# Performance work log

Hardware: AMD Instinct MI355X
Metric: run time of the kernel (lower is better)

## Reference

```python
import math
import jax, jax.numpy as jnp
from jax import lax
import numpy as np

D_MODEL = 1024
BATCH = 16
SEQ = 2048
DEPTH = 4
DEC_BATCH = 1
DEC_SEQ = 16384

EPS = 1e-6
N_EVEN = (DEPTH + 1) // 2
N_ODD = DEPTH // 2

A_HEADS = 8
A_KV_HEADS = 2
A_HEAD_DIM = 64
A_WINDOW = 128
A_BLOCK = 128
A_Q_DIM = A_HEADS * A_HEAD_DIM
A_KV_DIM = A_KV_HEADS * A_HEAD_DIM
T5_BUCKETS = 32
T5_MAX_DIST = 128

SSD_HEADS = 16
SSD_HEAD_DIM = 64
SSD_INNER = SSD_HEADS * SSD_HEAD_DIM
SSD_GROUPS = 2
SSD_STATE = 64
SSD_CONV = 5
SSD_CHUNK = 64
SSD_XBC = SSD_INNER + 2 * SSD_GROUPS * SSD_STATE

EV_SIZES = [A_Q_DIM, A_KV_DIM, A_KV_DIM, SSD_INNER, SSD_XBC, 2 * SSD_HEADS]
EV_IN = sum(EV_SIZES)
EV_SPLITS = np.cumsum(EV_SIZES)[:-1].tolist()
EV_MIX = A_Q_DIM + SSD_INNER
XBC_SPLITS = [SSD_INNER, SSD_INNER + SSD_GROUPS * SSD_STATE]

HG_HEADS = 8
HG_EXPAND = 128
HG_HEAD_V = D_MODEL // HG_HEADS
HG_FDIM = HG_HEADS * HG_EXPAND
HG_CHUNK = 32
OD_SIZES = [HG_FDIM, HG_FDIM, HG_FDIM, D_MODEL, D_MODEL]
OD_IN = sum(OD_SIZES)
OD_SPLITS = np.cumsum(OD_SIZES)[:-1].tolist()

D_FF = -(-8 * D_MODEL // (3 * 256)) * 256


def rmsnorm(x, w):
    xf = x.astype(jnp.float32)
    y = xf * lax.rsqrt(jnp.mean(xf * xf, axis=-1, keepdims=True) + EPS)
    return (y * w.astype(jnp.float32)).astype(x.dtype)


def _flip(t):
    return jnp.flip(t, axis=1)


def t5_bucket(rel):
    half = T5_BUCKETS // 2
    max_exact = half // 2
    n = np.abs(rel)
    large = max_exact + (np.log(np.maximum(n, 1) / max_exact)
                         / np.log(T5_MAX_DIST / max_exact) * (half - max_exact)).astype(np.int32)
    large = np.minimum(large, half - 1)
    return ((rel > 0).astype(np.int32) * half + np.where(n < max_exact, n, large)).astype(np.int32)


def windowed_gqa(q, k, v, sink, t5_bias):
    b, S = q.shape[:2]
    nb = S // A_BLOCK
    rep = A_HEADS // A_KV_HEADS
    pad = ((0, 0), (A_BLOCK, A_BLOCK), (0, 0), (0, 0))

    def bands(t):
        tb = jnp.pad(t, pad).reshape(b, nb + 2, A_BLOCK, A_KV_HEADS, A_HEAD_DIM)
        return jnp.concatenate([tb[:, :-2], tb[:, 1:-1], tb[:, 2:]], axis=2)

    kb, vb = bands(k), bands(v)
    qb = q.reshape(b, nb, A_BLOCK, A_KV_HEADS, rep, A_HEAD_DIM)
    s = jnp.einsum('bnqgrd,bnkgd->bngrqk', qb, kb,
                   preferred_element_type=jnp.float32) * (A_HEAD_DIM ** -0.5)
    qi = np.arange(A_BLOCK)[:, None]
    kj = np.arange(3 * A_BLOCK)[None, :] - A_BLOCK
    rel = kj - qi
    bias = jnp.transpose(t5_bias[t5_bucket(rel)], (2, 0, 1)).astype(jnp.float32)
    bias = bias.reshape(A_KV_HEADS, rep, A_BLOCK, 3 * A_BLOCK)
    kpos = np.arange(nb)[:, None, None] * A_BLOCK + kj[None]
    valid = (np.abs(rel)[None] <= A_WINDOW) & (kpos >= 0) & (kpos < S)
    s = jnp.where(valid[None, :, None, None], s + bias, -jnp.inf)
    sk = sink.astype(jnp.float32).reshape(1, 1, A_KV_HEADS, rep, 1, 1)
    m = jnp.maximum(jnp.max(s, axis=-1, keepdims=True), sk)
    p = jnp.exp(s - m)
    denom = jnp.sum(p, axis=-1, keepdims=True) + jnp.exp(sk - m)
    o = jnp.einsum('bngrqk,bnkgd->bnqgrd', (p / denom).astype(v.dtype), vb)
    return o.reshape(b, S, A_Q_DIM)


def dwconv_centred(x, w, bias):
    y = lax.conv_general_dilated(x, w[:, None, :].astype(x.dtype), window_strides=(1,),
                                 padding=((SSD_CONV // 2, SSD_CONV // 2),),
                                 dimension_numbers=('NWC', 'WIO', 'NWC'),
                                 feature_group_count=x.shape[-1])
    return y + bias.astype(x.dtype)


def ssd_scan(x, dt, a, bm, cm):
    b, S = x.shape[:2]
    L = SSD_CHUNK
    nc = S // L
    r = SSD_HEADS // SSD_GROUPS
    xc = (x.astype(jnp.float32) * dt[..., None]).reshape(b, nc, L, SSD_GROUPS, r, SSD_HEAD_DIM)
    cs = jnp.cumsum((dt * a).reshape(b, nc, L, SSD_GROUPS, r), axis=2)
    bc = bm.astype(jnp.float32).reshape(b, nc, L, SSD_GROUPS, SSD_STATE)
    cc = cm.astype(jnp.float32).reshape(b, nc, L, SSD_GROUPS, SSD_STATE)
    cst = jnp.moveaxis(cs, 2, -1)
    causal = np.tril(np.ones((L, L), dtype=bool))
    decay = jnp.exp(jnp.where(causal, cst[..., :, None] - cst[..., None, :], -jnp.inf))
    cb = jnp.einsum('bclgn,bcsgn->bcgls', cc, bc)
    y_diag = jnp.einsum('bcgrls,bcsgrp->bclgrp', cb[:, :, :, None] * decay, xc)
    xw = xc * jnp.exp(cs[:, :, -1:] - cs)[..., None]
    out_decay = jnp.exp(cs)
    chunk_decay = jnp.exp(cs[:, :, -1])

    def step(h, inp):
        b_c, x_c, c_c, od_c, dc = inp
        y = jnp.einsum('blgn,bgrpn->blgrp', c_c, h) * od_c[..., None]
        h = dc[..., None, None] * h + jnp.einsum('blgn,blgrp->bgrpn', b_c, x_c)
        return h, y

    h0 = jnp.zeros((b, SSD_GROUPS, r, SSD_HEAD_DIM, SSD_STATE), jnp.float32)
    seq = tuple(jnp.moveaxis(t, 1, 0) for t in (bc, xw, cc, out_decay, chunk_decay))
    _, y_off = lax.scan(step, h0, seq)
    y = y_diag + jnp.moveaxis(y_off, 0, 1)
    return y.reshape(b, S, SSD_HEADS, SSD_HEAD_DIM)


def ssd_mixer(z, xbc, dt_raw, conv_w, conv_b, a_log, dt_bias, d_skip, norm_w):
    b, S = z.shape[:2]
    xbc = jax.nn.silu(dwconv_centred(xbc, conv_w, conv_b))
    xs, bm, cm = jnp.split(xbc, XBC_SPLITS, axis=-1)
    xs = xs.reshape(b, S, SSD_HEADS, SSD_HEAD_DIM)
    bm = bm.reshape(b, S, SSD_GROUPS, SSD_STATE)
    cm = cm.reshape(b, S, SSD_GROUPS, SSD_STATE)
    dt = jax.nn.softplus(dt_raw.astype(jnp.float32).reshape(b, S, 2, SSD_HEADS)
                         + dt_bias.astype(jnp.float32))
    a = -jnp.exp(a_log.astype(jnp.float32))
    y = ssd_scan(xs, dt[:, :, 0], a[0], bm, cm)
    y = y + _flip(ssd_scan(_flip(xs), _flip(dt[:, :, 1]), a[1], _flip(bm), _flip(cm)))
    y = y + d_skip.astype(jnp.float32)[:, None] * xs.astype(jnp.float32)
    y = y.reshape(b, S, SSD_INNER) * jax.nn.silu(z.astype(jnp.float32))
    yg = y.reshape(b, S, SSD_GROUPS, SSD_INNER // SSD_GROUPS)
    yg = yg * lax.rsqrt(jnp.mean(yg * yg, axis=-1, keepdims=True) + EPS)
    return (yg.reshape(b, S, SSD_INNER) * norm_w.astype(jnp.float32)).astype(z.dtype)


def even_mixer(h, w_in, sink, t5_bias, conv_w, conv_b, a_log, dt_bias, d_skip, norm_w, w_out):
    b, S, _ = h.shape
    q, k, v, z, xbc, dt_raw = jnp.split(h @ w_in, EV_SPLITS, axis=-1)
    a_out = windowed_gqa(q.reshape(b, S, A_HEADS, A_HEAD_DIM),
                         k.reshape(b, S, A_KV_HEADS, A_HEAD_DIM),
                         v.reshape(b, S, A_KV_HEADS, A_HEAD_DIM), sink, t5_bias)
    b_out = ssd_mixer(z, xbc, dt_raw, conv_w, conv_b, a_log, dt_bias, d_skip, norm_w)
    return jnp.concatenate([a_out, b_out.astype(a_out.dtype)], axis=-1) @ w_out


def hgrn2_scan(q, k, v, logf):
    b, S = q.shape[:2]
    L = HG_CHUNK
    nc = S // L

    def chunks(t):
        return t.reshape(b, nc, L, *t.shape[2:])

    qc, kc, vc, gc = chunks(q), chunks(k), chunks(v), chunks(logf)
    G = jnp.cumsum(gc, axis=2)
    q_in = qc * jnp.exp(G)
    att = jnp.einsum('bclhk,bcshk->bchls', q_in, kc * jnp.exp(-G))
    att = jnp.where(np.tril(np.ones((L, L), dtype=bool)), att, 0.0)
    o_intra = jnp.einsum('bchls,bcshv->bclhv', att, vc)
    k_st = kc * jnp.exp(G[:, :, -1:] - G)
    chunk_decay = jnp.exp(G[:, :, -1])

    def step(st, inp):
        q_c, k_c, v_c, dc = inp
        o = jnp.einsum('blhk,bhkv->blhv', q_c, st)
        st = dc[..., None] * st + jnp.einsum('blhk,blhv->bhkv', k_c, v_c)
        return st, o

    s0 = jnp.zeros((b, HG_HEADS, HG_EXPAND, HG_HEAD_V), jnp.float32)
    seq = tuple(jnp.moveaxis(t, 1, 0) for t in (q_in, k_st, vc, chunk_decay))
    _, o_inter = lax.scan(step, s0, seq)
    return (o_intra + jnp.moveaxis(o_inter, 0, 1)).reshape(b, S, HG_HEADS, HG_HEAD_V)


def odd_mixer(h, w_in, lb, norm_w, w_out):
    b, S, _ = h.shape
    q, f_fwd, f_bwd, i, g = jnp.split(h @ w_in, OD_SPLITS, axis=-1)
    q = jax.nn.silu(q.astype(jnp.float32)).reshape(b, S, HG_HEADS, HG_EXPAND)
    i = i.astype(jnp.float32).reshape(b, S, HG_HEADS, HG_HEAD_V)
    lb = lb.reshape(HG_HEADS, HG_EXPAND)

    def gates(fraw):
        fr = fraw.astype(jnp.float32).reshape(b, S, HG_HEADS, HG_EXPAND)
        f = lb + (1.0 - lb) * jax.nn.sigmoid(fr)
        return (1.0 - lb) * jax.nn.sigmoid(-fr), jnp.log(f)

    k_f, lf_f = gates(f_fwd)
    k_b, lf_b = gates(f_bwd)
    o = hgrn2_scan(q, k_f, i, lf_f)
    o = o + _flip(hgrn2_scan(_flip(q), _flip(k_b), _flip(i), _flip(lf_b)))
    o = o * lax.rsqrt(jnp.mean(o * o, axis=-1, keepdims=True) + EPS) * norm_w.astype(jnp.float32)
    o = o.reshape(b, S, D_MODEL) * jax.nn.silu(g.astype(jnp.float32))
    return o.astype(h.dtype) @ w_out


def swiglu(h, wg, wu, wd):
    return (jax.nn.silu(h @ wg) * (h @ wu)) @ wd


def trunk(x, norm_gains, t5_bias, ev_w_in, attn_sink, ssd_conv_w, ssd_conv_b, ssd_a_log,
          ssd_dt_bias, ssd_d, ssd_norm_w, ev_w_out, od_w_in, hg_lower_bounds, hg_norm_w,
          od_w_out, ffn_w_gate, ffn_w_up, ffn_w_down):
    lb_soft = jax.nn.softmax(hg_lower_bounds.astype(jnp.float32), axis=0)
    lb_all = jnp.cumsum(lb_soft, axis=0) - lb_soft[0]
    for l in range(DEPTH):
        g = norm_gains[l]
        hn = rmsnorm(x, g[0])
        j = l // 2
        if l % 2 == 0:
            m = even_mixer(hn, ev_w_in[j], attn_sink[j], t5_bias, ssd_conv_w[j], ssd_conv_b[j],
                           ssd_a_log[j], ssd_dt_bias[j], ssd_d[j], ssd_norm_w[j], ev_w_out[j])
        else:
            m = odd_mixer(hn, od_w_in[j], lb_all[j], hg_norm_w[j], od_w_out[j])
        x = x + rmsnorm(m, g[1])
        f = swiglu(rmsnorm(x, g[2]), ffn_w_gate[l], ffn_w_up[l], ffn_w_down[l])
        x = x + rmsnorm(f, g[3])
    return x


def setup_inputs(seed: int = 0) -> dict:
    key = jax.random.key(seed)
# ... rest of the reference not shown
```

## Files before the change

### kernel.hip

```cpp
#include <hip/hip_runtime.h>
#include <hip/hip_cooperative_groups.h>
#include <cstdio>
#include <cstdint>
namespace cg = cooperative_groups;
__device__ __forceinline__ int tid_opaque() { int t = threadIdx.x; asm volatile("" : "+v"(t)); return t; }
namespace pg8 {
#define PG8_LAS __attribute__((address_space(3)))
typedef unsigned short bf16_t;
typedef short bf16x8 __attribute__((ext_vector_type(8)));
typedef float f32x4 __attribute__((ext_vector_type(4)));
typedef unsigned u32x4 __attribute__((ext_vector_type(4)));
constexpr int BM = 256, BK = 64, HALF = 128, HTB = HALF * BK * 2  , STAGE_BYTES = 8 * HTB, NXCD = 8, WGM = 8;

__host__ __device__ __forceinline__ int lds_byte(int r, int c) { const int st = (r >> 4) * 2 + (c >> 5), rr = r & 15, cc = c & 31, ob = rr * 64 + cc * 2; return st * 1024 + (ob ^ (((ob >> 9) & 1) << 5)); }
__host__ __device__ __forceinline__ void stage_rc(int b, int& R, int& C) { const int st = b / 1024, sb = b % 1024, swz = sb ^ (((sb >> 9) & 1) << 5); R = (st >> 1) * 16 + swz / 64; C = (st & 1) * 32 + (swz % 64) / 2; }
__host__ __device__ __forceinline__ int perm32(int rho) { const int n = rho >> 4, i = rho & 15; return 8 * (i >> 2) + 4 * n + (i & 3); }

struct Unit { int pm, pn; };
struct Gemm { const bf16_t* A; const bf16_t* Bt; int M, N, K; };

struct StaticOrder {
    int nM, nN, nwg, G, c;
    __host__ __device__ void init(int M, int N, int G_, int c_) { nM = M / BM; nN = N / BM; nwg = nM * nN; G = G_; c = c_; }
    __host__ __device__ bool next(int i, Unit& u) const {
// ... 364 lines not shown
#pragma unroll
                for (int e = 0; e < 4; ++e) { const float p = __expf(sc[kt][e] - mx); sc[kt][e] = p; sum += p; }
            sum += __shfl_xor(sum, 16); sum += __shfl_xor(sum, 32);
            const float inv = 1.f / (sum + __expf(snk - mx));
            f32x4 o[4];
#pragma unroll
            for (int dt = 0; dt < 4; ++dt) o[dt] = (f32x4){0.f, 0.f, 0.f, 0.f};
#pragma unroll
            for (int kk = 0; kk < 12; ++kk) {
                u32x4 pb; pb.x = pk2(sc[2 * kk][0], sc[2 * kk][1]); pb.y = pk2(sc[2 * kk][2], sc[2 * kk][3]); pb.z = pk2(sc[2 * kk + 1][0], sc[2 * kk + 1][1]); pb.w = pk2(sc[2 * kk + 1][2], sc[2 * kk + 1][3]);
                const bf16x8 bp = __builtin_bit_cast(bf16x8, pb);
#pragma unroll
                for (int dt = 0; dt < 4; ++dt) {
                    lptr vp = sVT + (16 * dt + r16) * VSB + (32 * kk + 4 * q4) * 2;
                    const u32x2 lo = *(const LAS u32x2*)vp, hi = *(const LAS u32x2*)(vp + 32);
                    const u32x4 av = (u32x4){lo.x, lo.y, hi.x, hi.y};
                    o[dt] = MFMA16(__builtin_bit_cast(bf16x8, av), bp, o[dt]);
                }
                __builtin_amdgcn_sched_barrier(0);
            }
            bf16* op = mix + (size_t)(row_q0 + qi) * MIXK + h * 64 + 4 * q4;
#pragma unroll
            for (int dt = 0; dt < 4; ++dt) { u32x2 ov; ov.x = pk2(o[dt][0] * inv, o[dt][1] * inv); ov.y = pk2(o[dt][2] * inv, o[dt][3] * inv); *(u32x2*)(op + 16 * dt) = ov; }
        }
    }
}

__device__ __forceinline__ void p_conv(const bf16* __restrict__ proj, bf16* xact, float* dtv, const float* __restrict__ cw, const float* __restrict__ cb, const float* __restrict__ dtb, int S) {
    const int gt = blockIdx.x * 512 + tid_opaque(), NT = gridDim.x * 512;
    for (int i = gt; i < MS * 160; i += NT) {
        const int row = i / 160, c8 = (i % 160) * 8, t = row % S;
        float acc[8];
#pragma unroll
        for (int e = 0; e < 8; ++e) acc[e] = cb[c8 + e];
#pragma unroll
        for (int k = 0; k < 5; ++k) { const int tt = t + k - 2;
            if (tt >= 0 && tt < S) { float xv[8]; unpack8(*(const u32x4*)(proj + (size_t)(row + k - 2) * EV_N + 1792 + c8), xv);
#pragma unroll
                for (int e = 0; e < 8; ++e) acc[e] += xv[e] * cw[k * 1280 + c8 + e]; } }
        u32x4 o; o.x = pk2(silu_f(acc[0]), silu_f(acc[1])); o.y = pk2(silu_f(acc[2]), silu_f(acc[3])); o.z = pk2(silu_f(acc[4]), silu_f(acc[5])); o.w = pk2(silu_f(acc[6]), silu_f(acc[7]));
        *(u32x4*)(xact + (size_t)row * 1280 + c8) = o;
    }
    for (int i = gt; i < MS * 32; i += NT) { const int row = i >> 5, c = i & 31;
        const float x = bf2f(proj[(size_t)row * EV_N + 3072 + c]) + dtb[c];
        dtv[i] = x > 20.f ? x : log1pf(__expf(x)); }
}

template <bool FINAL>
__device__ __forceinline__ void ssd_scan(lptr lds, const bf16* __restrict__ xact, const float* __restrict__ dtv, const float* __restrict__ a_log, float* ST, float* DEC, bf16* yF, bf16* yB) {
    const int tid = tid_opaque(), lane = tid & 63, w = tid >> 6, r16 = lane & 15, q4 = lane >> 4;
    constexpr int SB = 144;
    lptr sC = lds, sB = lds + 9216, sBT = lds + 18432, sXT = lds + 27648, sXwT = lds + 36864, sW = lds + 46080, sH = lds + 55296;
    LAS float* sdt = (LAS float*)(lds + 64512); LAS float* scs = sdt + 64;
    const int ti = w >> 1, tj0 = 2 * (w & 1);
    const int l_ld = tid >> 3, part = tid & 7;
    for (int u = blockIdx.x; u < 1024; u += gridDim.x) {
        const int dir = u & 1, h = (u >> 1) & 15, seg = u >> 5, g = h >> 3;
        const float a = -__expf(a_log[dir * 16 + h]);
        const int row_seg0 = seg * 512;
        bf16* ydir = dir ? yB : yF;
        f32x4 hacc[2];
#pragma unroll
        for (int jj = 0; jj < 2; ++jj) {
            if (FINAL) { const int p = 16 * (tj0 + jj) + r16, n0 = 16 * ti + 4 * q4; const float* sp = ST + (size_t)u * 4096 + n0 * 64 + p;
                hacc[jj] = (f32x4){sp[0], sp[64], sp[128], sp[192]};
                u32x2 hv; hv.x = pk2(hacc[jj][0], hacc[jj][1]); hv.y = pk2(hacc[jj][2], hacc[jj][3]); *(LAS u32x2*)(sH + p * SB + n0 * 2) = hv;
            } else hacc[jj] = (f32x4){0.f, 0.f, 0.f, 0.f};
        }
        float cs_tot = 0.f;
        for (int ci = 0; ci < 8; ++ci) {
            const int c = dir ? 7 - ci : ci, row_c0 = row_seg0 + c * 64;
            if (w == 0) { const int row = dir ? row_c0 + 63 - lane : row_c0 + lane; const float dt = dtv[row * 32 + dir * 16 + h]; float x = dt * a;
#pragma unroll
                for (int o = 1; o < 64; o <<= 1) { const float y = __shfl_up(x, o); if (lane >= o) x += y; }
                sdt[lane] = dt; scs[lane] = x; }
            const int row_l = dir ? row_c0 + 63 - l_ld : row_c0 + l_ld;
            const bf16* xr = xact + (size_t)row_l * 1280;
            const u32x4 xv = *(const u32x4*)(xr + h * 64 + 8 * part), bv = *(const u32x4*)(xr + 1024 + g * 64 + 8 * part);
            *(LAS u32x4*)(sB + l_ld * SB + part * 16) = bv;
            if (FINAL) { const u32x4 cv = *(const u32x4*)(xr + 1152 + g * 64 + 8 * part); *(LAS u32x4*)(sC + l_ld * SB + part * 16) = cv; }
            { LAS bf16* bt = (LAS bf16*)(sBT + (8 * part) * SB) + l_ld; constexpr int RS = SB / 2;
              bt[0] = (bf16)(bv.x & 0xffffu); bt[RS] = (bf16)(bv.x >> 16); bt[2 * RS] = (bf16)(bv.y & 0xffffu); bt[3 * RS] = (bf16)(bv.y >> 16);
              bt[4 * RS] = (bf16)(bv.z & 0xffffu); bt[5 * RS] = (bf16)(bv.z >> 16); bt[6 * RS] = (bf16)(bv.w & 0xffffu); bt[7 * RS] = (bf16)(bv.w >> 16); }
            if (FINAL) { LAS bf16* xt = (LAS bf16*)(sXT + (8 * part) * SB) + l_ld; constexpr int RS = SB / 2;
              xt[0] = (bf16)(xv.x & 0xffffu); xt[RS] = (bf16)(xv.x >> 16); xt[2 * RS] = (bf16)(xv.y & 0xffffu); xt[3 * RS] = (bf16)(xv.y >> 16);
              xt[4 * RS] = (bf16)(xv.z & 0xffffu); xt[5 * RS] = (bf16)(xv.z >> 16); xt[6 * RS] = (bf16)(xv.w & 0xffffu); xt[7 * RS] = (bf16)(xv.w >> 16); }
            __syncthreads();
            const float cs_last = scs[63];
            { const float wl = __expf(cs_last - scs[l_ld]) * sdt[l_ld]; float xf[8]; unpack8(xv, xf);
              LAS bf16* xt = (LAS bf16*)(sXwT + (8 * part) * SB) + l_ld; constexpr int RS = SB / 2;
#pragma unroll
              for (int e = 0; e < 8; ++e) xt[e * RS] = (bf16)f2bf(xf[e] * wl); }
            __syncthreads();
            if (FINAL) {
                f32x4 yo[2];
#pragma unroll
                for (int jj = 0; jj < 2; ++jj) { const int j = tj0 + jj;
                    f32x4 acc = (f32x4){0.f, 0.f, 0.f, 0.f};
                    if (j <= ti) {
#pragma unroll
                        for (int ks = 0; ks < 2; ++ks) acc = MFMA16(ldfrag(sC, 16 * ti + r16, SB, 32 * ks + 8 * q4), ldfrag(sB, 16 * j + r16, SB, 32 * ks + 8 * q4), acc);
                    }
                    const int s = 16 * j + r16; const float css = scs[s], dts = sdt[s];
#pragma unroll
                    for (int e = 0; e < 4; ++e) { const int l = 16 * ti + 4 * q4 + e; const float v = (s <= l) ? acc[e] * __expf(scs[l] - css) * dts : 0.f;
                        *((LAS bf16*)(sW + l * SB) + s) = (bf16)f2bf(v); }
                    f32x4 y2 = (f32x4){0.f, 0.f, 0.f, 0.f};
#pragma unroll
                    for (int ks = 0; ks < 2; ++ks) y2 = MFMA16(ldfrag(sC, 16 * ti + r16, SB, 32 * ks + 8 * q4), ldfrag(sH, 16 * j + r16, SB, 32 * ks + 8 * q4), y2);
                    yo[jj] = y2;
                }
                __syncthreads();
#pragma unroll
                for (int jj = 0; jj < 2; ++jj) { const int j = tj0 + jj;
                    f32x4 acc = (f32x4){0.f, 0.f, 0.f, 0.f};
#pragma unroll
                    for (int ks = 0; ks < 2; ++ks) acc = MFMA16(ldfrag(sW, 16 * ti + r16, SB, 32 * ks + 8 * q4), ldfrag(sXT, 16 * j + r16, SB, 32 * ks + 8 * q4), acc);
#pragma unroll
                    for (int e = 0; e < 4; ++e) { const int l = 16 * ti + 4 * q4 + e; const float y = acc[e] + __expf(scs[l]) * yo[jj][e];
                        const int row = dir ? row_c0 + 63 - l : row_c0 + l; ydir[(size_t)row * D + h * 64 + 16 * j + r16] = (bf16)f2bf(y); }
                }
            }
            const float dcay = __expf(cs_last);
#pragma unroll
            for (int jj = 0; jj < 2; ++jj) { hacc[jj] = hacc[jj] * dcay;
#pragma unroll
                for (int ks = 0; ks < 2; ++ks) hacc[jj] = MFMA16(ldfrag(sBT, 16 * ti + r16, SB, 32 * ks + 8 * q4), ldfrag(sXwT, 16 * (tj0 + jj) + r16, SB, 32 * ks + 8 * q4), hacc[jj]);
                if (FINAL) { const int p = 16 * (tj0 + jj) + r16, n0 = 16 * ti + 4 * q4;
                    u32x2 hv; hv.x = pk2(hacc[jj][0], hacc[jj][1]); hv.y = pk2(hacc[jj][2], hacc[jj][3]); *(LAS u32x2*)(sH + p * SB + n0 * 2) = hv; }
            }
            cs_tot += cs_last;
            __syncthreads();
        }
        if (!FINAL) {
#pragma unroll
            for (int jj = 0; jj < 2; ++jj) { const int p = 16 * (tj0 + jj) + r16, n0 = 16 * ti + 4 * q4; float* sp = ST + (size_t)u * 4096 + n0 * 64 + p;
                sp[0] = hacc[jj][0]; sp[64] = hacc[jj][1]; sp[128] = hacc[jj][2]; sp[192] = hacc[jj][3]; }
            if (tid == 0) DEC[u] = __expf(cs_tot);
        }
    }
}
__device__ __forceinline__ void ssd_passB(float* ST, const float* __restrict__ DEC, int nseq, int nseg) {
    const int gt = blockIdx.x * 512 + tid_opaque(), NT = gridDim.x * 512;
    const int total = nseq * 32 * 4096;
    for (int e = gt; e < total; e += NT) {
        const int el = e & 4095, chain = e >> 12, hd = chain & 31, seq = chain >> 5, h = hd >> 1, dir = hd & 1;
        float run = 0.f;
        for (int i = 0; i < nseg; ++i) { const int sl = dir ? nseg - 1 - i : i, u = ((seq * nseg + sl) * 16 + h) * 2 + dir;
            float* sp = ST + (size_t)u * 4096 + el; const float t = *sp; *sp = run; run = DEC[u] * run + t; }
    }
}
__device__ __forceinline__ void ssd_post(const bf16* __restrict__ proj, const bf16* __restrict__ xact, const bf16* __restrict__ yF, const bf16* __restrict__ yB, bf16* mix, const float* __restrict__ dsk, const float* __restrict__ nw) {
    const int tid = tid_opaque(), lane = tid & 63, wave = tid >> 6;
    const int gw = blockIdx.x * 8 + wave, NGW = gridDim.x * 8;
    for (int it = gw; it < MS * 2; it += NGW) {
        const int row = it >> 1, grp = it & 1, c = grp * 512 + lane * 8;
        float a[8], b[8], x[8], z[8], y[8];
        unpack8(*(const u32x4*)(yF + (size_t)row * D + c), a); unpack8(*(const u32x4*)(yB + (size_t)row * D + c), b);
        unpack8(*(const u32x4*)(xact + (size_t)row * 1280 + c), x); unpack8(*(const u32x4*)(proj + (size_t)row * EV_N + 768 + c), z);
        const float dd = dsk[c >> 6]; float ss = 0.f;
#pragma unroll
        for (int e = 0; e < 8; ++e) { y[e] = (a[e] + b[e] + dd * x[e]) * silu_f(z[e]); ss += y[e] * y[e]; }
        const float rs = rsqrtf(wave_sum(ss) * (1.f / 512.f) + EPS);
        const f32x4 w0 = *(const f32x4*)(nw + c), w1 = *(const f32x4*)(nw + c + 4);
        u32x4 o; o.x = pk2(y[0] * rs * w0.x, y[1] * rs * w0.y); o.y = pk2(y[2] * rs * w0.z, y[3] * rs * w0.w); o.z = pk2(y[4] * rs * w1.x, y[5] * rs * w1.y); o.w = pk2(y[6] * rs * w1.z, y[7] * rs * w1.w);
        *(u32x4*)(mix + (size_t)row * MIXK + 512 + c) = o;
    }
}

template <bool FINAL>
__device__ __forceinline__ void hg_scan(lptr lds, const bf16* __restrict__ proj, const float* __restrict__ lbraw, int j, float* ST, float* DEC, bf16* oF, bf16* oB) {
    const int tid = tid_opaque(), lane = tid & 63, w = tid >> 6, r16 = lane & 15, q4 = lane >> 4;
    constexpr int SQB = 272, STB = 80;
    lptr sQ = lds, sKn = lds + 8704, sKsT = lds + 17408, sVT = lds + 27648, sAtt = lds + 37888, sSt = lds + 40448;
    LAS float* sdc = (LAS float*)(lds + 75264); LAS float* spart = (LAS float*)(lds + 75776);
    const int k = tid & 127, part = tid >> 7;
    for (int u = blockIdx.x; u < 512; u += gridDim.x) {
        const int dir = u & 1, h = (u >> 1) & 7, seg = u >> 4;
        const float lb = (j == 0) ? 0.f : 1.f / (1.f + __expf(lbraw[h * 128 + k] - lbraw[1024 + h * 128 + k]));
        const int row_seg0 = seg * 512;
        bf16* odir = dir ? oB : oF;
        f32x4 sacc[8];
#pragma unroll
        for (int vt = 0; vt < 8; ++vt) {
            if (FINAL) { const int v = 16 * vt + r16, k0 = 16 * w + 4 * q4; const float* sp = ST + (size_t)u * 16384 + k0 * 128 + v;
                sacc[vt] = (f32x4){sp[0], sp[128], sp[256], sp[384]};
                u32x2 hv; hv.x = pk2(sacc[vt][0], sacc[vt][1]); hv.y = pk2(sacc[vt][2], sacc[vt][3]); *(LAS u32x2*)(sSt + v * SQB + k0 * 2) = hv;
            } else sacc[vt] = (f32x4){0.f, 0.f, 0.f, 0.f};
        }
        float gtot = 0.f;
        for (int ci = 0; ci < 16; ++ci) {
            const int c = dir ? 15 - ci : ci, row_c0 = row_seg0 + c * 32;
            float qv[8], kk[8], G[8]; float run = 0.f; unsigned vp[4];
#pragma unroll
            for (int i = 0; i < 8; ++i) { const int l = 8 * part + i, row = dir ? row_c0 + 31 - l : row_c0 + l;
                const bf16* pr = proj + (size_t)row * OD_N + h * 128 + k;
                const float fr = bf2f(pr[1024 + dir * 1024]);
                if (FINAL) qv[i] = silu_f(bf2f(pr[0]));
                const unsigned vb = pr[3072];
                if (i & 1) vp[i >> 1] |= vb << 16; else vp[i >> 1] = vb;
                const float sig = 1.f / (1.f + __expf(-fr)); const float f = lb + (1.f - lb) * sig;
                kk[i] = (1.f - lb) * (1.f - sig); run += __logf(fmaxf(f, 1e-30f)); G[i] = run; }
            spart[part * 128 + k] = run;
            *(LAS u32x4*)(sVT + k * STB + part * 16) = (u32x4){vp[0], vp[1], vp[2], vp[3]};
            __syncthreads();
            float prefix = 0.f, total = 0.f;
#pragma unroll
            for (int pp = 0; pp < 4; ++pp) { const float t = spart[pp * 128 + k]; total += t; if (pp < part) prefix += t; }
            float ks8[8];
#pragma unroll
            for (int i = 0; i < 8; ++i) { const float Gi = prefix + G[i]; const int l = 8 * part + i;
                if (FINAL) { *((LAS bf16*)(sQ + l * SQB) + k) = (bf16)f2bf(qv[i] * __expf(Gi)); *((LAS bf16*)(sKn + l * SQB) + k) = (bf16)f2bf(kk[i] * __expf(fminf(-Gi, 80.f))); }
                ks8[i] = kk[i] * __expf(total - Gi); }
            *(LAS u32x4*)(sKsT + k * STB + part * 16) = (u32x4){pk2(ks8[0], ks8[1]), pk2(ks8[2], ks8[3]), pk2(ks8[4], ks8[5]), pk2(ks8[6], ks8[7])};
            if (part == 0) { sdc[k] = __expf(total); gtot += total; }
            __syncthreads();
            f32x4 oacc[2];
            if (FINAL) {
                if (w < 4) { const int i = w >> 1, jt = w & 1; f32x4 acc = (f32x4){0.f, 0.f, 0.f, 0.f};
                    if (jt <= i) {
#pragma unroll
                        for (int ks = 0; ks < 4; ++ks) acc = MFMA16(ldfrag(sQ, 16 * i + r16, SQB, 32 * ks + 8 * q4), ldfrag(sKn, 16 * jt + r16, SQB, 32 * ks + 8 * q4), acc);
                    }
                    const int s = 16 * jt + r16;
#pragma unroll
                    for (int e = 0; e < 4; ++e) { const int l = 16 * i + 4 * q4 + e; *((LAS bf16*)(sAtt + l * STB) + s) = (bf16)f2bf((s <= l) ? acc[e] : 0.f); }
                }
#pragma unroll
                for (int lt = 0; lt < 2; ++lt) { f32x4 acc = (f32x4){0.f, 0.f, 0.f, 0.f};
#pragma unroll
                    for (int ks = 0; ks < 4; ++ks) acc = MFMA16(ldfrag(sQ, 16 * lt + r16, SQB, 32 * ks + 8 * q4), ldfrag(sSt, 16 * w + r16, SQB, 32 * ks + 8 * q4), acc);
                    oacc[lt] = acc; }
                __syncthreads();
#pragma unroll
                for (int lt = 0; lt < 2; ++lt) { oacc[lt] = MFMA16(ldfrag(sAtt, 16 * lt + r16, STB, 8 * q4), ldfrag(sVT, 16 * w + r16, STB, 8 * q4), oacc[lt]);
#pragma unroll
                    for (int e = 0; e < 4; ++e) { const int l = 16 * lt + 4 * q4 + e, row = dir ? row_c0 + 31 - l : row_c0 + l;
                        odir[(size_t)row * D + h * 128 + 16 * w + r16] = (bf16)f2bf(oacc[lt][e]); } }
            }
            { const bf16x8 af = ldfrag(sKsT, 16 * w + r16, STB, 8 * q4);
              const f32x4 dcv = *(const LAS f32x4*)(sdc + 16 * w + 4 * q4);
#pragma unroll
              for (int vt = 0; vt < 8; ++vt) { sacc[vt] = sacc[vt] * dcv; sacc[vt] = MFMA16(af, ldfrag(sVT, 16 * vt + r16, STB, 8 * q4), sacc[vt]);
                  if (FINAL) { const int v = 16 * vt + r16, k0 = 16 * w + 4 * q4;
                      u32x2 hv; hv.x = pk2(sacc[vt][0], sacc[vt][1]); hv.y = pk2(sacc[vt][2], sacc[vt][3]); *(LAS u32x2*)(sSt + v * SQB + k0 * 2) = hv; } } }
            __syncthreads();
        }
        if (!FINAL) {
#pragma unroll
            for (int vt = 0; vt < 8; ++vt) { const int v = 16 * vt + r16, k0 = 16 * w + 4 * q4; float* sp = ST + (size_t)u * 16384 + k0 * 128 + v;
                sp[0] = sacc[vt][0]; sp[128] = sacc[vt][1]; sp[256] = sacc[vt][2]; sp[384] = sacc[vt][3]; }
            if (part == 0) DEC[u * 128 + k] = __expf(gtot);
        }
    }
}
__device__ __forceinline__ void hg_passB(float* ST, const float* __restrict__ DEC, int nseq, int nseg) {
    const int gt = blockIdx.x * 512 + tid_opaque(), NT = gridDim.x * 512;
    const int total = nseq * 16 * 16384;
    for (int e = gt; e < total; e += NT) {
        const int el = e & 16383, chain = e >> 14, hd = chain & 15, seq = chain >> 4, h = hd >> 1, dir = hd & 1;
        float run = 0.f;
        for (int i = 0; i < nseg; ++i) { const int sl = dir ? nseg - 1 - i : i, u = ((seq * nseg + sl) * 8 + h) * 2 + dir;
            float* sp = ST + (size_t)u * 16384 + el; const float t = *sp; *sp = run; run = DEC[u * 128 + (el >> 7)] * run + t; }
    }
}
__device__ __forceinline__ void hg_post(const bf16* __restrict__ proj, const bf16* __restrict__ oF, const bf16* __restrict__ oB, bf16* mix, const float* __restrict__ nw) {
    const int tid = tid_opaque(), lane = tid & 63, wave = tid >> 6;
    const int gw = blockIdx.x * 8 + wave, NGW = gridDim.x * 8;
    for (int row = gw; row < MS; row += NGW) {
        const int c = lane * 16;
        float a[16], b[8], gg[16];
        unpack8(*(const u32x4*)(oF + (size_t)row * D + c), b);
#pragma unroll
        for (int e = 0; e < 8; ++e) a[e] = b[e];
        unpack8(*(const u32x4*)(oF + (size_t)row * D + c + 8), b);
#pragma unroll
        for (int e = 0; e < 8; ++e) a[8 + e] = b[e];
        unpack8(*(const u32x4*)(oB + (size_t)row * D + c), b);
#pragma unroll
        for (int e = 0; e < 8; ++e) a[e] += b[e];
        unpack8(*(const u32x4*)(oB + (size_t)row * D + c + 8), b);
#pragma unroll
        for (int e = 0; e < 8; ++e) a[8 + e] += b[e];
        unpack8(*(const u32x4*)(proj + (size_t)row * OD_N + 4096 + c), b);
#pragma unroll
        for (int e = 0; e < 8; ++e) gg[e] = b[e];
        unpack8(*(const u32x4*)(proj + (size_t)row * OD_N + 4096 + c + 8), b);
#pragma unroll
        for (int e = 0; e < 8; ++e) gg[8 + e] = b[e];
        float ss = 0.f;
#pragma unroll
        for (int e = 0; e < 16; ++e) ss += a[e] * a[e];
        ss += __shfl_xor(ss, 1); ss += __shfl_xor(ss, 2); ss += __shfl_xor(ss, 4);
        const float rs = rsqrtf(ss * (1.f / 128.f) + EPS);
        float o[16];
#pragma unroll
        for (int e = 0; e < 16; ++e) o[e] = a[e] * rs * nw[(c & 127) + e] * silu_f(gg[e]);
        u32x4 o0, o1; o0.x = pk2(o[0], o[1]); o0.y = pk2(o[2], o[3]); o0.z = pk2(o[4], o[5]); o0.w = pk2(o[6], o[7]);
        o1.x = pk2(o[8], o[9]); o1.y = pk2(o[10], o[11]); o1.z = pk2(o[12], o[13]); o1.w = pk2(o[14], o[15]);
        *(u32x4*)(mix + (size_t)row * D + c) = o0; *(u32x4*)(mix + (size_t)row * D + c + 8) = o1;
    }
}

constexpr int PH_PER_SLAB = 1 + 2 * (11 + 10);
constexpr int N_PHASES = 1 + NSLAB * PH_PER_SLAB;

__global__ void __launch_bounds__(512, 2) mega(Params P) {
    extern __shared__ __attribute__((aligned(16))) unsigned char lds_raw[];
    lptr lds = (lptr)lds_raw;
    cg::grid_group grid = cg::this_grid();
    const int lo = P.ph_lo, hi = P.ph_hi; int pc = 0;
#define PH(...) do { if (pc >= lo && pc < hi) { __VA_ARGS__; if (pc + 1 < hi) grid.sync(); } ++pc; } while (0)
    unsigned char* ws = P.ws;
    bf16* HN = (bf16*)(ws + WS_HN); bf16* PROJ = (bf16*)(ws + WS_PROJ); bf16* XACT = (bf16*)(ws + WS_XACT); bf16* MIX = (bf16*)(ws + WS_MIX);
    float* MB = (float*)(ws + WS_M); bf16* YF = (bf16*)(ws + WS_M); bf16* YB = (bf16*)(ws + WS_M + 32 * MiB);
    float* ST = (float*)(ws + WS_ST); float* DEC = (float*)(ws + WS_DEC); float* DTV = (float*)(ws + WS_DT);
    const float* NG = P.in[2];

    PH(p0_weights(P, lds));
#pragma unroll 1
    for (int slab = 0; slab < NSLAB; ++slab) {
        const float* xin = (slab < 2) ? P.in[0] + (size_t)slab * MS * D : P.in[1];
        float* X = P.out + (size_t)slab * MS * D;
        const int S = (slab < 2) ? 2048 : 16384, nseq = MS / S, nseg = S / 512;
        PH(p_init(xin, X, HN, NG));
#pragma unroll 1
        for (int l = 0; l < DEPTH; ++l) {
            const int j = l >> 1; const float* g = NG + (size_t)l * 4 * D;
            if ((l & 1) == 0) {
                PH({ pg8::Gemm gm{HN, (const bf16*)(ws + WS_EVIN + j * SZ_EVIN), MS, EV_N, D}; pg8::StaticOrder so; so.init(MS, EV_N, gridDim.x, blockIdx.x);
                     pg8::EpiBf16 ep{PROJ, EV_N}; pg8::gemm_phase<pg8::EpiBf16, pg8::StaticOrder, true, true>(lds, gm, so, ep); });
                PH({ p_attn(lds, PROJ, MIX, P.in[3], P.in[5] + j * 8, S);
                     p_conv(PROJ, XACT, DTV, P.in[6] + (size_t)j * 5 * 1280, P.in[7] + j * 1280, P.in[9] + j * 32, S); });
                PH(ssd_scan<false>(lds, XACT, DTV, P.in[8] + j * 32, ST, DEC, YF, YB));
                PH(ssd_passB(ST, DEC, nseq, nseg));
                PH(ssd_scan<true>(lds, XACT, DTV, P.in[8] + j * 32, ST, DEC, YF, YB));
                PH(ssd_post(PROJ, XACT, YF, YB, MIX, P.in[10] + j * 16, P.in[11] + j * 1024));
                PH({ pg8::Gemm gm{MIX, (const bf16*)(ws + WS_EVOUT + j * SZ_EVOUT), MS, D, MIXK}; pg8::StaticOrder so; so.init(MS, D, gridDim.x, blockIdx.x);
                     pg8::EpiF32 ep{MB, D}; pg8::gemm_phase<pg8::EpiF32, pg8::StaticOrder, true, true>(lds, gm, so, ep); });
            } else {
                PH({ pg8::Gemm gm{HN, (const bf16*)(ws + WS_ODIN + j * SZ_ODIN), MS, OD_N, D}; pg8::StaticOrder so; so.init(MS, OD_N, gridDim.x, blockIdx.x);
                     pg8::EpiBf16 ep{PROJ, OD_N}; pg8::gemm_phase<pg8::EpiBf16, pg8::StaticOrder, true, true>(lds, gm, so, ep); });
                PH(hg_scan<false>(lds, PROJ, P.in[14], j, ST, DEC, YF, YB));
                PH(hg_passB(ST, DEC, nseq, nseg));
                PH(hg_scan<true>(lds, PROJ, P.in[14], j, ST, DEC, YF, YB));
                PH(hg_post(PROJ, YF, YB, MIX, P.in[15] + j * 128));
                PH({ pg8::Gemm gm{MIX, (const bf16*)(ws + WS_ODOUT + j * SZ_ODOUT), MS, D, D}; pg8::StaticOrder so; so.init(MS, D, gridDim.x, blockIdx.x);
                     pg8::EpiF32 ep{MB, D}; pg8::gemm_phase<pg8::EpiF32, pg8::StaticOrder, true, true>(lds, gm, so, ep); });
            }
            PH(p_resnorm(X, MB, HN, g + D, g + 2 * D));
            PH({ pg8::Gemm gm{HN, (const bf16*)(ws + WS_FFGU + l * SZ_FFGU), MS, FF2, D}; pg8::StaticOrder so; so.init(MS, FF2, gridDim.x, blockIdx.x);
                 pg8::EpiSwiGLU ep{PROJ, FF}; pg8::gemm_phase<pg8::EpiSwiGLU, pg8::StaticOrder, true, true>(lds, gm, so, ep); });
            PH({ pg8::Gemm gm{PROJ, (const bf16*)(ws + WS_FFD + l * SZ_FFD), MS, D, FF}; pg8::StaticOrder so; so.init(MS, D, gridDim.x, blockIdx.x);
                 pg8::EpiF32 ep{MB, D}; pg8::gemm_phase<pg8::EpiF32, pg8::StaticOrder, true, true>(lds, gm, so, ep); });
            PH(p_resnorm(X, MB, HN, g + 3 * D, (l + 1 < DEPTH) ? g + 4 * D : nullptr));
        }
    }
#undef PH
}

#ifndef N_LAUNCH_MODE
#define N_LAUNCH_MODE 1
#endif
extern "C" void kernel_launch(void* const* d_in, const int* in_sizes, int n_in, void* d_out, int out_size, void* d_ws, size_t ws_size, hipStream_t stream) {
    static int grid = 0;
    if (grid == 0) {
        if (n_in != 20 || ws_size < WS_END) { fprintf(stderr, "kernel_launch: unexpected n_in %d / ws %zu\n", n_in, ws_size); grid = -1; return; }
        int dev = 0, cus = 0, per_cu = 0;
        hipGetDevice(&dev); hipDeviceGetAttribute(&cus, hipDeviceAttributeMultiprocessorCount, dev);
        hipFuncSetAttribute((const void*)mega, hipFuncAttributeMaxDynamicSharedMemorySize, LDS_BYTES);
        hipOccupancyMaxActiveBlocksPerMultiprocessor(&per_cu, (const void*)mega, 512, LDS_BYTES);
        (void)hipGetLastError();
        if (per_cu < 1) per_cu = 1;
        grid = cus * 1;
        if (grid > 256) grid = 256;
    }
    if (grid < 0) return;
    Params p{};
    for (int i = 0; i < 20; ++i) p.in[i] = (const float*)d_in[i];
    p.out = (float*)d_out; p.ws = (unsigned char*)d_ws;
#if N_LAUNCH_MODE == 1
    p.ph_lo = 0; p.ph_hi = N_PHASES;
    void* args[] = {&p};
    hipError_t e = hipLaunchCooperativeKernel((const void*)mega, dim3(grid), dim3(512), args, LDS_BYTES, stream);
    if (e != hipSuccess) fprintf(stderr, "cooperative launch failed: %s (grid %d)\n", hipGetErrorString(e), grid);
#else
    for (int ph = 0; ph < N_PHASES; ++ph) { p.ph_lo = ph; p.ph_hi = ph + 1; hipLaunchKernelGGL(mega, dim3(grid), dim3(512), LDS_BYTES, stream, p); }
#endif
}
```

Before: 14.42 ms.

## Replace cooperative grid sync with hierarchical per-XCD atomic barrier

Swaps the cooperative-groups grid.sync between phases for a custom two-level barrier. Blocks first arrive on a counter for their XCD, then one representative per XCD arrives on a top-level counter; XCD membership is read from a hardware register. The goal is to cut the cost of the many phase barriers in the persistent megakernel by keeping most atomic traffic inside each XCD. In exchange it adds spin-waits with timeout escapes, a per-launch memset of the barrier words at the start of the workspace, and relies on that workspace region and an LDS slot not overlapping existing data.

```diff
diff --git a/kernel.hip b/kernel.hip
--- a/kernel.hip
+++ b/kernel.hip
@@ -690,6 +690,74 @@
     }
 }
 
+
+#define XB_TMO      128
+#define XB_XCNT(j)  (256  + 64 * (j))
+#define XB_XSUB(j)  (1280 + 64 * (j))
+#define XB_XGEN(j)  (2304 + 64 * (j))
+#define XB_TOP      3328
+#define XB_TOPGEN   3392
+#define XCD_BAR_WORDS 3456
+#define XB_SPIN_CAP (1u << 18)
+__device__ __forceinline__ unsigned xb_ld(unsigned* p)              { return __hip_atomic_load(p, __ATOMIC_RELAXED, __HIP_MEMORY_SCOPE_AGENT); }
+__device__ __forceinline__ unsigned xb_add(unsigned* p, unsigned v) { return __hip_atomic_fetch_add(p, v, __ATOMIC_RELAXED, __HIP_MEMORY_SCOPE_AGENT); }
+__device__ __forceinline__ unsigned xb_xcc_id() { return (unsigned)__builtin_amdgcn_s_getreg((3 << 11) | 20) & 0xFu; }
+#define XB_SPIN(cond, bar) do { unsigned _sp = 0; while (cond) { __builtin_amdgcn_s_sleep(1); \
+    if ((++_sp & 255u) == 0u) { if (xb_ld(&(bar)[XB_TMO])) break; if (_sp > XB_SPIN_CAP) { atomicAdd(&(bar)[XB_TMO], 1u); break; } } } } while (0)
+
+struct XcdBarrier {
+    unsigned* bar; unsigned x;
+    volatile LAS unsigned* st;
+};
+
+__device__ __forceinline__ XcdBarrier xcd_barrier_post(unsigned* bar, volatile LAS unsigned* st) {
+    XcdBarrier b; b.bar = bar; b.x = xb_xcc_id(); b.st = st;
+    if (threadIdx.x == 0) (void)xb_add(&bar[XB_XCNT(b.x)], 1u);
+    return b;
+}
+__device__ __forceinline__ void xcd_barrier_complete(unsigned* bar, unsigned x, unsigned& nloc, unsigned& nx) {
+    const unsigned G = gridDim.x * gridDim.y * gridDim.z;
+    unsigned sum, cnt, mine, sp = 0u;
+    for (;;) {
+        sum = 0u; cnt = 0u; mine = 0u;
+#pragma unroll
+        for (unsigned j = 0; j < 16; ++j) { const unsigned c = xb_ld(&bar[XB_XCNT(j)]); sum += c; cnt += (c > 0u) ? 1u : 0u; mine = (j == x) ? c : mine; }
+        if (sum == G) break;
+        __builtin_amdgcn_s_sleep(1);
+        if ((++sp & 255u) == 0u) { if (xb_ld(&bar[XB_TMO])) break; if (sp > XB_SPIN_CAP) { atomicAdd(&bar[XB_TMO], 1u); break; } }
+    }
+    nloc = mine > 0u ? mine : 1u; nx = cnt > 0u ? cnt : 1u;
+}
+
+__device__ __forceinline__ void xcd_barrier(const XcdBarrier& b) {
+    asm volatile("s_waitcnt vmcnt(0)" ::: "memory");
+    __syncthreads();
+    if (threadIdx.x == 0) {
+        unsigned* bar = b.bar;
+        __builtin_amdgcn_s_waitcnt(0);
+        unsigned nloc = b.st[0], nx = b.st[1];
+        if (nloc == 0u) { xcd_barrier_complete(bar, b.x, nloc, nx); b.st[0] = nloc; b.st[1] = nx; }
+        const unsigned old = xb_add(&bar[XB_XSUB(b.x)], 1u);
+        const unsigned gen = old / nloc;
+        if (old + 1u == (gen + 1u) * nloc) {
+            __builtin_amdgcn_fence(__ATOMIC_RELEASE, "agent");
+            asm volatile("s_waitcnt vmcnt(0)" ::: "memory");
+            const unsigned og = xb_add(&bar[XB_TOP], 1u);
+            const unsigned tg = og / nx;
+            if (og + 1u == (tg + 1u) * nx) xb_add(&bar[XB_TOPGEN], 1u);
+            else XB_SPIN(xb_ld(&bar[XB_TOPGEN]) == tg, bar);
+            __builtin_amdgcn_fence(__ATOMIC_ACQUIRE, "agent");
+            xb_add(&bar[XB_XGEN(b.x)], 1u);
+            asm volatile("s_waitcnt vmcnt(0)" ::: "memory");
+        } else {
+            XB_SPIN(xb_ld(&bar[XB_XGEN(b.x)]) == gen, bar);
+            __builtin_amdgcn_fence(__ATOMIC_ACQUIRE, "agent");
+            asm volatile("s_waitcnt vmcnt(0)" ::: "memory");
+        }
+    }
+    __syncthreads();
+}
+
 constexpr int PH_PER_SLAB = 1 + 2 * (11 + 10);
 constexpr int N_PHASES = 1 + NSLAB * PH_PER_SLAB;
 
@@ -697,8 +765,12 @@
     extern __shared__ __attribute__((aligned(16))) unsigned char lds_raw[];
     lptr lds = (lptr)lds_raw;
     cg::grid_group grid = cg::this_grid();
+    volatile LAS unsigned* xst = (volatile LAS unsigned*)(lds + 139264);
+    if (threadIdx.x < 2) xst[threadIdx.x] = 0u;
+    __syncthreads();
+    XcdBarrier xbar = xcd_barrier_post((unsigned*)P.ws, xst);
     const int lo = P.ph_lo, hi = P.ph_hi; int pc = 0;
-#define PH(...) do { if (pc >= lo && pc < hi) { __VA_ARGS__; if (pc + 1 < hi) grid.sync(); } ++pc; } while (0)
+#define PH(...) do { if (pc >= lo && pc < hi) { __VA_ARGS__; if (pc + 1 < hi) { if (pc == 0) grid.sync(); else xcd_barrier(xbar); } } ++pc; } while (0)
     unsigned char* ws = P.ws;
     bf16* HN = (bf16*)(ws + WS_HN); bf16* PROJ = (bf16*)(ws + WS_PROJ); bf16* XACT = (bf16*)(ws + WS_XACT); bf16* MIX = (bf16*)(ws + WS_MIX);
     float* MB = (float*)(ws + WS_M); bf16* YF = (bf16*)(ws + WS_M); bf16* YB = (bf16*)(ws + WS_M + 32 * MiB);
@@ -768,6 +840,7 @@
     for (int i = 0; i < 20; ++i) p.in[i] = (const float*)d_in[i];
     p.out = (float*)d_out; p.ws = (unsigned char*)d_ws;
 #if N_LAUNCH_MODE == 1
+    (void)hipMemsetAsync(d_ws, 0, 16384, stream);
     p.ph_lo = 0; p.ph_hi = N_PHASES;
     void* args[] = {&p};
     hipError_t e = hipLaunchCooperativeKernel((const void*)mega, dim3(grid), dim3(512), args, LDS_BYTES, stream);
```

After: 11.70 ms. 18.8% less time.
